# Kernel optimization log

Hardware: AMD Instinct MI355X
Metric: run time of the kernel (lower is better)

Reference implementation:

```python
import jax, jax.numpy as jnp
from jax import lax
import numpy as np

D_MODEL = 1024
BATCH = 4
SEQ = 4096
DEPTH = 2
DEC_BATCH = 8
DEC_SEQ = 32

CHUNK = 64
D_A = D_MODEL
CONV_A_W = 3
D_B = D_MODEL
CONV_B_W = 4
LRU_BLOCKS = 8
LRU_BW = D_B // LRU_BLOCKS
LRU_C = 8.0
D_C = D_MODEL
C_HEADS = 8
C_HD = D_C // C_HEADS
PEER_HEADS = 8
PEER_DQ = 256
PEER_DH = PEER_DQ // 2
N_KEYS = 128
N_EXPERTS = N_KEYS * N_KEYS
PEER_TOPK = 16
PEER_BLOCK = 128
ALPHA = (2.0 * DEPTH) ** 0.25
BETA = (8.0 * DEPTH) ** -0.25
LN_EPS = 1e-5
RMS_EPS = 1e-6
IN_SPLITS = (D_A, D_A, D_A, D_B, D_B, D_C, D_C, D_C, D_C, D_MODEL, D_MODEL, D_MODEL)
IN_COLS = sum(IN_SPLITS)


def layer_norm(x, g, b):
    xf = x.astype(jnp.float32)
    mu = jnp.mean(xf, axis=-1, keepdims=True)
    var = jnp.mean(jnp.square(xf - mu), axis=-1, keepdims=True)
    return ((xf - mu) * lax.rsqrt(var + LN_EPS) * g + b).astype(x.dtype)


def causal_dwconv(u, past, w):
    width = w.shape[0]
    t_len = u.shape[1]
    full = jnp.concatenate([past.astype(u.dtype), u], axis=1)
    y = sum(full[:, k:k + t_len] * w[k] for k in range(width))
    return y, full[:, full.shape[1] - (width - 1):]


def rg_lru(x, w_a, b_a, w_x, b_x, lam, h0):
    bsz, t_len, _ = x.shape
    xf = x.astype(jnp.float32)
    xb = xf.reshape(bsz, t_len, LRU_BLOCKS, LRU_BW)
    r = jax.nn.sigmoid(jnp.einsum('btni,nij->btnj', xb, w_a).reshape(bsz, t_len, D_B) + b_a)
    gi = jax.nn.sigmoid(jnp.einsum('btni,nij->btnj', xb, w_x).reshape(bsz, t_len, D_B) + b_x)
    log_a = -LRU_C * r * jax.nn.softplus(-lam.astype(jnp.float32))
    a = jnp.exp(log_a)
    u = jnp.sqrt(-jnp.expm1(2.0 * log_a)) * (gi * xf)
    u = u.at[:, 0].add(a[:, 0] * h0.astype(jnp.float32))

    def combine(left, right):
        a1, b1 = left
        a2, b2 = right
        return a1 * a2, a2 * b1 + b2

    _, h = lax.associative_scan(combine, (a, u), axis=1)
    return h.astype(x.dtype), h[:, -1].astype(x.dtype)


def hgrn2_chunk(s0, blk):
    q, k, v, logf = blk
    l_len = q.shape[1]
    b = jnp.cumsum(logf, axis=1)
    mask = jnp.tril(jnp.ones((l_len, l_len), dtype=bool))
    diff = b[:, :, None] - b[:, None, :]
    decay = jnp.exp(jnp.where(mask[None, :, :, None, None], diff, -jnp.inf))
    att = jnp.einsum('bthd,bshd,btshd->bhts', q, k, decay)
    o = (jnp.einsum('bthd,bhde->bthe', q * jnp.exp(b), s0)
         + jnp.einsum('bhts,bshe->bthe', att, v))
    b_last = b[:, -1]
    s_new = (jnp.exp(b_last)[..., None] * s0
             + jnp.einsum('bshd,bshe->bhde', k * jnp.exp(b_last[:, None] - b), v))
    return s_new, o


def hgrn2(q, k, v, logf, s0):
    bsz, t_len, nh, _ = q.shape
    l_len = min(CHUNK, t_len)
    n_chunks = t_len // l_len

    def to_chunks(t):
        return t.reshape(bsz, n_chunks, l_len, nh, t.shape[-1]).swapaxes(0, 1)

    s_t, o = lax.scan(hgrn2_chunk, s0, (to_chunks(q), to_chunks(k), to_chunks(v), to_chunks(logf)))
    o = o.swapaxes(0, 1).reshape(bsz, t_len, nh, o.shape[-1])
    return o, s_t


def peer_block(xt, wq, keys, u_tab, v_tab):
    n = xt.shape[0]
    q = (xt @ wq).reshape(n, PEER_HEADS, 2, PEER_DH)
    s = jnp.einsum('nhpd,hpkd->nhpk', q, keys).astype(jnp.float32)
    sv, si = lax.top_k(s, PEER_TOPK)
    cand = (sv[:, :, 0, :, None] + sv[:, :, 1, None, :]).reshape(n, PEER_HEADS, PEER_TOPK * PEER_TOPK)
    cid = (si[:, :, 0, :, None] * N_KEYS + si[:, :, 1, None, :]).reshape(n, PEER_HEADS, PEER_TOPK * PEER_TOPK)
    top_s, top_p = lax.top_k(cand, PEER_TOPK)
    expert = jnp.take_along_axis(cid, top_p, axis=-1)
    g = jax.nn.softmax(top_s, axis=-1)
    h = jax.nn.gelu(jnp.einsum('nd,nhkd->nhk', xt, u_tab[expert]), approximate=False)
    return jnp.einsum('nhk,nhkd->nd', (g * h).astype(xt.dtype), v_tab[expert])


def peer(x, wq, keys, u_tab, v_tab):
    bsz, t_len, d = x.shape
    n = bsz * t_len
    blk = PEER_BLOCK if n % PEER_BLOCK == 0 else n
    xt = x.reshape(n // blk, blk, d)
    out = lax.map(lambda t: peer_block(t, wq, keys, u_tab, v_tab), xt)
    return out.reshape(bsz, t_len, d)


def trunk_layer(x, past_a, past_b, h0, s0, lb, w_in, b_in, conv_a_w, conv_b_w, conv_b_b,
                lru_wa, lru_ba, lru_wx, lru_bx, lru_lambda, hgrn_norm_g, w_out_a, w_out_b,
                w_out_c, w_o, ln1_g, ln1_b, peer_wq, peer_keys, peer_u, peer_v, ln2_g, ln2_b):
    bsz, t_len, _ = x.shape
    z = x @ w_in + b_in
    split_points = np.cumsum(IN_SPLITS)[:-1].tolist()
    a_b, a_c, a_x, b_x, b_g, c_q, c_f, c_i, c_g, g_a, g_b, g_c = jnp.split(z, split_points, axis=-1)

    conv_a, new_a = causal_dwconv(a_c * a_x, past_a, conv_a_w)
    y_a = (a_b * conv_a) @ w_out_a

    conv_b, new_b = causal_dwconv(b_x, past_b, conv_b_w)
    lru_out, h_t = rg_lru(conv_b + conv_b_b, lru_wa, lru_ba, lru_wx, lru_bx, lru_lambda, h0)
    y_b = (jax.nn.gelu(b_g, approximate=False) * lru_out) @ w_out_b

    def heads(t):
        return t.astype(jnp.float32).reshape(bsz, t_len, C_HEADS, C_HD)

    lb_h = lb.reshape(C_HEADS, C_HD)
    f = lb_h + (1.0 - lb_h) * jax.nn.sigmoid(heads(c_f))
    o, s_t = hgrn2(jax.nn.silu(heads(c_q)), 1.0 - f, heads(c_i), jnp.log(f), s0.astype(jnp.float32))
    o = o * lax.rsqrt(jnp.mean(jnp.square(o), axis=-1, keepdims=True) + RMS_EPS) * hgrn_norm_g
    o = o * jax.nn.silu(heads(c_g))
    y_c = o.reshape(bsz, t_len, D_C).astype(x.dtype) @ w_out_c

    merged = jax.nn.sigmoid(g_a) * y_a + jax.nn.sigmoid(g_b) * y_b + jax.nn.sigmoid(g_c) * y_c
    x = layer_norm(ALPHA * x + merged @ w_o, ln1_g, ln1_b)
    x = layer_norm(ALPHA * x + peer(x, peer_wq, peer_keys, peer_u, peer_v), ln2_g, ln2_b)
    return x, new_a, new_b, h_t, s_t.astype(x.dtype)


def setup_inputs(seed: int = 0) -> dict:
    key = jax.random.key(seed)
    ks = jax.random.split(key, 32)
    nrm = jax.random.normal
    f32 = jnp.float32
    a0 = jax.random.uniform(ks[15], (DEPTH, D_B), f32, 0.9, 0.999)
    a_root = a0 ** (1.0 / LRU_C)
    lru_lambda = jnp.log(a_root) - jnp.log1p(-a_root)
    return {
        'x_prompt': nrm(ks[0], (BATCH, SEQ, D_MODEL), f32),
        'x_sample': nrm(ks[1], (DEC_BATCH, DEC_SEQ, D_MODEL), f32),
        'state_conv_a': nrm(ks[2], (DEPTH, DEC_BATCH, CONV_A_W - 1, D_A), f32),
        'state_conv_b': nrm(ks[3], (DEPTH, DEC_BATCH, CONV_B_W - 1, D_B), f32),
        'state_lru': 0.5 * nrm(ks[4], (DEPTH, DEC_BATCH, D_B), f32),
        'state_hgrn': 0.5 * nrm(ks[5], (DEPTH, DEC_BATCH, C_HEADS, C_HD, C_HD), f32),
        'w_in': nrm(ks[6], (DEPTH, D_MODEL, IN_COLS), f32) * D_MODEL ** -0.5,
        'b_in': 0.02 * nrm(ks[7], (DEPTH, IN_COLS), f32),
        'conv_a_w': nrm(ks[8], (DEPTH, CONV_A_W, D_A), f32) * CONV_A_W ** -0.5,
        'conv_b_w': nrm(ks[9], (DEPTH, CONV_B_W, D_B), f32) * CONV_B_W ** -0.5,
        'conv_b_b': 0.02 * nrm(ks[10], (DEPTH, D_B), f32),
        'lru_wa': nrm(ks[11], (DEPTH, LRU_BLOCKS, LRU_BW, LRU_BW), f32) * LRU_BW ** -0.5,
        'lru_ba': 0.02 * nrm(ks[12], (DEPTH, D_B), f32),
        'lru_wx': nrm(ks[13], (DEPTH, LRU_BLOCKS, LRU_BW, LRU_BW), f32) * LRU_BW ** -0.5,
        'lru_bx': 0.02 * nrm(ks[14], (DEPTH, D_B), f32),
        'lru_lambda': lru_lambda,
        'hgrn_lb_logits': 0.5 * nrm(ks[16], (DEPTH, D_C), f32),
        'hgrn_norm_g': 1.0 + 0.05 * nrm(ks[17], (DEPTH, C_HD), f32),
        'w_out_a': nrm(ks[18], (DEPTH, D_A, D_MODEL), f32) * D_A ** -0.5,
        'w_out_b': nrm(ks[19], (DEPTH, D_B, D_MODEL), f32) * D_B ** -0.5,
        'w_out_c': nrm(ks[20], (DEPTH, D_C, D_MODEL), f32) * D_C ** -0.5,
        'w_o': nrm(ks[21], (DEPTH, D_MODEL, D_MODEL), f32) * (BETA * D_MODEL ** -0.5),
        'ln1_g': 1.0 + 0.05 * nrm(ks[22], (DEPTH, D_MODEL), f32),
        'ln1_b': 0.02 * nrm(ks[23], (DEPTH, D_MODEL), f32),
        'peer_wq': nrm(ks[24], (DEPTH, D_MODEL, PEER_HEADS * PEER_DQ), f32) * D_MODEL ** -0.5,
        'peer_keys': nrm(ks[25], (DEPTH, PEER_HEADS, 2, N_KEYS, PEER_DH), f32) * PEER_DH ** -0.5,
        'peer_u': nrm(ks[26], (DEPTH, N_EXPERTS, D_MODEL), f32) * D_MODEL ** -0.5,
        'peer_v': nrm(ks[27], (DEPTH, N_EXPERTS, D_MODEL), f32) * (BETA * PEER_HEADS ** -0.5),
        'ln2_g': 1.0 + 0.05 * nrm(ks[28], (DEPTH, D_MODEL), f32),
        'ln2_b': 0.02 * nrm(ks[29], (DEPTH, D_MODEL), f32),
    }


def reference(x_prompt, x_sample, state_conv_a, state_conv_b, state_lru, state_hgrn,
              w_in, b_in, conv_a_w, conv_b_w, conv_b_b, lru_wa, lru_ba, lru_wx, lru_bx,
              lru_lambda, hgrn_lb_logits, hgrn_norm_g, w_out_a, w_out_b, w_out_c, w_o,
              ln1_g, ln1_b, peer_wq, peer_keys, peer_u, peer_v, ln2_g, ln2_b):
    p = jax.nn.softmax(hgrn_lb_logits.astype(jnp.float32), axis=0)
    lbs = jnp.cumsum(p, axis=0) - p[0]
    xp, xs = x_prompt, x_sample
    bp = xp.shape[0]
    pa_l, pb_l, ph_l, ps_l = [], [], [], []
    sa_l, sb_l, sh_l, ss_l = [], [], [], []
    for l in range(DEPTH):
        lp = (w_in[l], b_in[l], conv_a_w[l], conv_b_w[l], conv_b_b[l], lru_wa[l], lru_ba[l],
              lru_wx[l], lru_bx[l], lru_lambda[l], hgrn_norm_g[l], w_out_a[l], w_out_b[l],
              w_out_c[l], w_o[l], ln1_g[l], ln1_b[l], peer_wq[l], peer_keys[l], peer_u[l],
              peer_v[l], ln2_g[l], ln2_b[l])
        xp, pa, pb, ph, ps = trunk_layer(
            xp,
            jnp.zeros((bp, CONV_A_W - 1, D_A), xp.dtype),
            jnp.zeros((bp, CONV_B_W - 1, D_B), xp.dtype),
            jnp.zeros((bp, D_B), xp.dtype),
            jnp.zeros((bp, C_HEADS, C_HD, C_HD), xp.dtype),
            lbs[l], *lp)
        xs, sa, sb, sh, ss = trunk_layer(
            xs, state_conv_a[l], state_conv_b[l], state_lru[l], state_hgrn[l], lbs[l], *lp)
        pa_l.append(pa); pb_l.append(pb); ph_l.append(ph); ps_l.append(ps)
        sa_l.append(sa); sb_l.append(sb); sh_l.append(sh); ss_l.append(ss)
    return (xp, xs,
            jnp.stack(pa_l), jnp.stack(pb_l), jnp.stack(ph_l), jnp.stack(ps_l),
            jnp.stack(sa_l), jnp.stack(sb_l), jnp.stack(sh_l), jnp.stack(ss_l))
```

## Files before the change

### kernel.hip

```cpp
#include <hip/hip_runtime.h>
#include <hip/hip_bf16.h>
#include <hip/hip_cooperative_groups.h>
#include <cstdio>
namespace cg = cooperative_groups;

typedef unsigned short bfu;
using bf16x8 = __attribute__((ext_vector_type(8))) short;
using f32x4 = __attribute__((ext_vector_type(4))) float;
#define DEVI __device__ __forceinline__

constexpr float ALPHA = 1.41421356237f;
constexpr int NCOL = 12288;

constexpr size_t O_WIN = 0;
constexpr size_t O_WOA = O_WIN + 25165824;
constexpr size_t O_WOB = O_WOA + 2097152;
constexpr size_t O_WOC = O_WOB + 2097152;
constexpr size_t O_WO = O_WOC + 2097152;
constexpr size_t O_WQ = O_WO + 2097152;
constexpr size_t O_KEYS = O_WQ + 4194304;
constexpr size_t O_LRU = O_KEYS + 524288;
constexpr size_t O_UTB = O_LRU + 524288;
constexpr size_t O_VTB = O_UTB + 33554432;
constexpr size_t O_LBS = O_VTB + 33554432;
// ... 142 lines not shown
#define EPI_ROW (wr_ * 64 + m * 16 + fq_ * 4 + j)
#define EPI_COL (wc_ * 64 + n * 16 + fr_)

DEVI void transpose_tile(const float* __restrict__ src, bfu* __restrict__ dst, int R, int C, int r0, int c0, float* tile, int tid) {
  __syncthreads();
  {
    int tx = tid & 15, ty = tid >> 4;
#pragma unroll
    for (int i = 0; i < 4; ++i) {
      int r = ty + i * 16;
      float4 v = *reinterpret_cast<const float4*>(src + (long)(r0 + r) * C + c0 + tx * 4);
      float* tp = tile + r * 65 + tx * 4;
      tp[0] = v.x; tp[1] = v.y; tp[2] = v.z; tp[3] = v.w;
    }
  }
  __syncthreads();
  {
    int c = tid >> 2, rs = (tid & 3) * 16;
    unsigned pk[8];
#pragma unroll
    for (int i = 0; i < 8; ++i) {
      unsigned lo = f2b(tile[(rs + 2 * i) * 65 + c]);
      unsigned hi = f2b(tile[(rs + 2 * i + 1) * 65 + c]);
      pk[i] = lo | (hi << 16);
    }
    uint4* dp = reinterpret_cast<uint4*>(dst + (long)(c0 + c) * R + r0 + rs);
    dp[0] = make_uint4(pk[0], pk[1], pk[2], pk[3]);
    dp[1] = make_uint4(pk[4], pk[5], pk[6], pk[7]);
  }
}
DEVI void convert_chunk(const float* __restrict__ src, bfu* __restrict__ dst, int tid) {
  int o = tid * 8;
  float4 a = *reinterpret_cast<const float4*>(src + o);
  float4 b = *reinterpret_cast<const float4*>(src + o + 4);
  uint4 r;
  r.x = f2b(a.x) | ((unsigned)f2b(a.y) << 16);
  r.y = f2b(a.z) | ((unsigned)f2b(a.w) << 16);
  r.z = f2b(b.x) | ((unsigned)f2b(b.y) << 16);
  r.w = f2b(b.z) | ((unsigned)f2b(b.w) << 16);
  *reinterpret_cast<uint4*>(dst + o) = r;
}

typedef float f32x2 __attribute__((ext_vector_type(2)));
constexpr float U_SCALE = 64.f, V_SCALE = 8.f;
DEVI void convert_chunk_fp8(const float* __restrict__ src, unsigned char* __restrict__ dst, float scale, int tid) {
  int o = tid * 16;
  uint4 r;
  unsigned rr[4];
#pragma unroll
  for (int q = 0; q < 4; ++q) {
    float4 a = *reinterpret_cast<const float4*>(src + o + q * 4);
    int p = __builtin_amdgcn_cvt_pk_fp8_f32(a.x * scale, a.y * scale, 0, false);
    p = __builtin_amdgcn_cvt_pk_fp8_f32(a.z * scale, a.w * scale, p, true);
    rr[q] = (unsigned)p;
  }
  r = make_uint4(rr[0], rr[1], rr[2], rr[3]);
  *reinterpret_cast<uint4*>(dst + o) = r;
}

DEVI void phase_prep(const Params& P, int l, char* smem) {
  const int tid = ltid();
  char* ws = P.ws;
  float* tile = reinterpret_cast<float*>(smem);
  const int NT_WIN = 3072, NT_SQ = 256, NT_WQ = 512, NT_LRU = 64;
  const int T0 = NT_WIN, T1 = T0 + 4 * NT_SQ, T2 = T1 + NT_WQ, T3 = T2 + NT_LRU;
  const int C0 = T3 + 128, C1 = C0 + 4096, C2 = C1 + 4096;
  const int X0 = C2;
  const int L0 = X0 + (l == 0 ? 8 : 0);
  for (int id = blockIdx.x; id < L0; id += gridDim.x) {
    if (id < T0) {
      int tr = id / 192, tc = id % 192;
      transpose_tile(P.in[6] + (long)l * 1024 * 12288, (bfu*)(ws + O_WIN), 1024, 12288, tr * 64, tc * 64, tile, tid);
    } else if (id < T1) {
      int q = id - T0, w = q >> 8, t = q & 255;
      const float* src = P.in[18 + w] + (long)l * 1048576;
      bfu* dst = (bfu*)(ws + (w == 0 ? O_WOA : w == 1 ? O_WOB : w == 2 ? O_WOC : O_WO));
      transpose_tile(src, dst, 1024, 1024, (t >> 4) * 64, (t & 15) * 64, tile, tid);
    } else if (id < T2) {
      int q = id - T1;
      transpose_tile(P.in[24] + (long)l * 2097152, (bfu*)(ws + O_WQ), 1024, 2048, (q >> 5) * 64, (q & 31) * 64, tile, tid);
    } else if (id < T3) {
      int q = id - T2, mtx = q >> 2, t = q & 3, g = mtx >> 3, nb = mtx & 7;
      const float* src = P.in[g == 0 ? 11 : 13] + (long)l * 131072 + nb * 16384;
      transpose_tile(src, (bfu*)(ws + O_LRU) + mtx * 16384, 128, 128, (t >> 1) * 64, (t & 1) * 64, tile, tid);
    } else if (id < C0) {
      int q = id - T3;
      convert_chunk(P.in[25] + (long)l * 262144 + (long)q * 2048, (bfu*)(ws + O_KEYS) + (long)q * 2048, tid);
    } else if (id < C1) {
      int q = id - C0;
      convert_chunk_fp8(P.in[26] + (long)l * 16777216 + (long)q * 4096, (unsigned char*)(ws + O_UTB) + (long)q * 4096, U_SCALE, tid);
    } else if (id < C2) {
      int q = id - C1;
      convert_chunk_fp8(P.in[27] + (long)l * 16777216 + (long)q * 4096, (unsigned char*)(ws + O_VTB) + (long)q * 4096, V_SCALE, tid);
    } else {
      int q = id - X0;
      int c = (q & 3) * 256 + tid, ll = q >> 2;
      float a0 = P.in[16][c], a1 = P.in[16][1024 + c];
      float mx = fmaxf(a0, a1);
      float e0 = __expf(a0 - mx), e1 = __expf(a1 - mx);
      float p1 = e1 / (e0 + e1);
      float* lbs = (float*)(ws + O_LBS);
      lbs[ll * 1024 + c] = (ll == 0) ? 0.f : p1;
    }
  }
}

DEVI void phase_xcopy(const Params& P) {
  const int tid = ltid();
  bfu* xb = (bfu*)(P.ws + O_XB);
  for (int it = blockIdx.x; it < 16640; it += gridDim.x) {
    TokInfo ti = tokinfo(it);
    const float* src = ti.sample ? P.in[1] + (long)(ti.seq * 32 + ti.t) * 1024 : P.in[0] + (long)(ti.seq * 4096 + ti.t) * 1024;
    float* dst = xrow(P, it);
    int c = tid * 4;
    float4 v = *reinterpret_cast<const float4*>(src + c);
    *reinterpret_cast<float4*>(dst + c) = v;
    uint2 r;
    r.x = f2b(v.x) | ((unsigned)f2b(v.y) << 16);
    r.y = f2b(v.z) | ((unsigned)f2b(v.w) << 16);
    *reinterpret_cast<uint2*>(xb + (long)it * 1024 + c) = r;
  }
}

DEVI void phase_inproj(const Params& P, int l, int pass, char* smem) {
  const int tid = ltid();
  const int ntok = pass ? 8192 : 8448, base = pass ? 8448 : 0;
  const int nM = ntok / 128, nN = 96;
  const bfu* xb = (const bfu*)(P.ws + O_XB) + (long)base * 1024;
  const bfu* wT = (const bfu*)(P.ws + O_WIN);
  bfu* z = (bfu*)(P.ws + O_Z);
  const float* bin = P.in[7] + l * NCOL;
  for (int id = blockIdx.x; id < nM * nN; id += gridDim.x) {
    int pm, pn; tile_rc(id, nM, nN, pm, pn);
    f32x4 acc[4][4]; ZERO_ACC(acc);
    gemm_core(acc, xb + (long)pm * 128 * 1024, 1024, wT + (long)pn * 128 * 1024, 1024, 1024, smem, tid);
    EPI_LOOP {
      int row = pm * 128 + EPI_ROW, col = pn * 128 + EPI_COL;
      z[(long)row * NCOL + col] = f2b(acc[m][n][j] + bin[col]);
    }
  }
}

DEVI void load4bf(const bfu* p, float (&o)[4]) {
  uint2 v = *reinterpret_cast<const uint2*>(p);
  o[0] = __uint_as_float(v.x << 16); o[1] = __uint_as_float(v.x & 0xFFFF0000u);
  o[2] = __uint_as_float(v.y << 16); o[3] = __uint_as_float(v.y & 0xFFFF0000u);
}
DEVI void store4bf(bfu* p, const float (&v)[4]) {
  uint2 r;
  r.x = f2b(v[0]) | ((unsigned)f2b(v[1]) << 16);
  r.y = f2b(v[2]) | ((unsigned)f2b(v[3]) << 16);
  *reinterpret_cast<uint2*>(p) = r;
}
DEVI void mixab_row(const Params& P, int l, int base, int lt, int tid) {
  const int it = base + lt;
  const TokInfo ti = tokinfo(it);
  const int T = ti.sample ? 32 : 4096;
  const bfu* z = (const bfu*)(P.ws + O_Z);
  const int c = tid * 4;
  float pk[3][4];
#pragma unroll
  for (int k = 0; k < 3; ++k) {
    int tt = ti.t - 2 + k;
    if (tt >= 0) {
      const bfu* zr = z + (long)(lt - 2 + k) * NCOL;
      float ac[4], ax[4];
      load4bf(zr + 1024 + c, ac); load4bf(zr + 2048 + c, ax);
#pragma unroll
      for (int i = 0; i < 4; ++i) pk[k][i] = ac[i] * ax[i];
    } else if (ti.sample) {
      float4 v = *reinterpret_cast<const float4*>(P.in[2] + ((long)(l * 8 + ti.seq) * 2 + (tt + 2)) * 1024 + c);
      pk[k][0] = v.x; pk[k][1] = v.y; pk[k][2] = v.z; pk[k][3] = v.w;
    } else {
#pragma unroll
      for (int i = 0; i < 4; ++i) pk[k][i] = 0.f;
    }
  }
  {
    float ab[4], o[4];
    load4bf(z + (long)lt * NCOL + c, ab);
    const float* w = P.in[8] + (long)l * 3 * 1024 + c;
#pragma unroll
    for (int i = 0; i < 4; ++i) o[i] = ab[i] * (w[i] * pk[0][i] + w[1024 + i] * pk[1][i] + w[2048 + i] * pk[2][i]);
    store4bf((bfu*)(P.ws + O_UA) + (long)lt * 1024 + c, o);
    if (ti.t >= T - 2) {
      int r = ti.t - (T - 2);
      float* dst = ti.sample ? P.out + OUT_CAS + ((long)(l * 8 + ti.seq) * 2 + r) * 1024 + c
                             : P.out + OUT_CAP + ((long)(l * 4 + ti.seq) * 2 + r) * 1024 + c;
      *reinterpret_cast<float4*>(dst) = make_float4(pk[2][0], pk[2][1], pk[2][2], pk[2][3]);
    }
  }
  float xk[4][4];
#pragma unroll
  for (int k = 0; k < 4; ++k) {
    int tt = ti.t - 3 + k;
    if (tt >= 0) {
      load4bf(z + (long)(lt - 3 + k) * NCOL + 3072 + c, xk[k]);
    } else if (ti.sample) {
      float4 v = *reinterpret_cast<const float4*>(P.in[3] + ((long)(l * 8 + ti.seq) * 3 + (tt + 3)) * 1024 + c);
      xk[k][0] = v.x; xk[k][1] = v.y; xk[k][2] = v.z; xk[k][3] = v.w;
    } else {
#pragma unroll
      for (int i = 0; i < 4; ++i) xk[k][i] = 0.f;
    }
  }
  {
    const float* w = P.in[9] + (long)l * 4 * 1024 + c;
    const float* bb = P.in[10] + (long)l * 1024 + c;
    float o[4];
#pragma unroll
    for (int i = 0; i < 4; ++i)
      o[i] = w[i] * xk[0][i] + w[1024 + i] * xk[1][i] + w[2048 + i] * xk[2][i] + w[3072 + i] * xk[3][i] + bb[i];
    store4bf((bfu*)(P.ws + O_CB) + (long)lt * 1024 + c, o);
    if (ti.t >= T - 3) {
      int r = ti.t - (T - 3);
      float* dst = ti.sample ? P.out + OUT_CBS + ((long)(l * 8 + ti.seq) * 3 + r) * 1024 + c
                             : P.out + OUT_CBP + ((long)(l * 4 + ti.seq) * 3 + r) * 1024 + c;
      *reinterpret_cast<float4*>(dst) = make_float4(xk[3][0], xk[3][1], xk[3][2], xk[3][3]);
    }
  }
}

struct ChunkInfo { int lt0, L, sample, seqi, c; };
DEVI ChunkInfo chunkinfo(int ck) {
  ChunkInfo r;
  if (ck < 128) { r.seqi = ck >> 6; r.c = ck & 63; r.lt0 = r.seqi * 4096 + r.c * 64; r.L = 64; r.sample = 0; }
  else { r.seqi = ck - 128; r.c = 0; r.lt0 = 8192 + r.seqi * 32; r.L = 32; r.sample = 1; }
  return r;
}

DEVI void h1_item(const Params& P, int l, int ck, int h, char* smem, int tid) {
  const ChunkInfo ci = chunkinfo(ck);
  const int lane = tid & 63, w = tid >> 6, fr = lane & 15, fq = lane >> 4;
  bfu* VT = (bfu*)smem;
  bfu* KT = VT + 128 * 72;
  float* tots = (float*)(smem + 36864);
  float* decl = tots + 256;
  const int d = tid & 127, hf = tid >> 7, L = ci.L, Lh = L >> 1;
  const float lb = ((const float*)(P.ws + O_LBS))[l * 1024 + h * 128 + d];
  const bfu* Z = (const bfu*)(P.ws + O_Z);
  const bfu* zf = Z + (long)ci.lt0 * NCOL + 6 * 1024 + h * 128 + d;
  const bfu* zi = Z + (long)ci.lt0 * NCOL + 7 * 1024 + h * 128 + d;
  __syncthreads();
  float tot = 0.f;
#pragma unroll 8
  for (int s = hf * Lh; s < hf * Lh + Lh; ++s) {
    float f = lb + (1.f - lb) * sigmoidf_(b2f(zf[(long)s * NCOL]));
    tot += __logf(f);
  }
  tots[hf * 128 + d] = tot;
  __syncthreads();
  float run = hf ? 0.f : tots[128 + d];
#pragma unroll 8
  for (int s = hf * Lh + Lh - 1; s >= hf * Lh; --s) {
    float f = lb + (1.f - lb) * sigmoidf_(b2f(zf[(long)s * NCOL]));
    KT[d * 72 + s] = f2b((1.f - f) * __expf(run));
    VT[d * 72 + s] = zi[(long)s * NCOL];
    run += __logf(f);
  }
  if (L == 32) {
    for (int s = 32 + hf * 16; s < 48 + hf * 16; ++s) { KT[d * 72 + s] = 0; VT[d * 72 + s] = 0; }
  }
  if (hf == 0) {
    float dc = __expf(tots[d] + tots[128 + d]);
    decl[d] = dc;
    if (!ci.sample) ((float*)(P.ws + O_DEC))[((ci.seqi * 8 + h) * 64 + ci.c) * 128 + d] = dc;
  }
  __syncthreads();
  f32x4 acc[2][8];
#pragma unroll
  for (int mi = 0; mi < 2; ++mi)
#pragma unroll
    for (int n = 0; n < 8; ++n) acc[mi][n] = f32x4{0.f, 0.f, 0.f, 0.f};
#pragma unroll
  for (int kk = 0; kk < 2; ++kk) {
    bf16x8 a[2];
#pragma unroll
    for (int mi = 0; mi < 2; ++mi) a[mi] = *reinterpret_cast<const bf16x8*>(VT + ((2 * w + mi) * 16 + fr) * 72 + kk * 32 + fq * 8);
#pragma unroll
    for (int n = 0; n < 8; ++n) {
      bf16x8 b = *reinterpret_cast<const bf16x8*>(KT + (n * 16 + fr) * 72 + kk * 32 + fq * 8);
#pragma unroll
      for (int mi = 0; mi < 2; ++mi) acc[mi][n] = __builtin_amdgcn_mfma_f32_16x16x32_bf16(a[mi], b, acc[mi][n], 0, 0, 0);
    }
  }
  if (!ci.sample) {
    bfu* US = (bfu*)(P.ws + O_US) + ((long)((ci.seqi * 8 + h) * 64 + ci.c) << 14);
#pragma unroll
    for (int mi = 0; mi < 2; ++mi) {
      __builtin_amdgcn_sched_barrier(0);
      bfu* bp = US + ((2 * w + mi) * 16 + fq * 4) * 128 + fr;
#pragma unroll
      for (int n = 0; n < 8; ++n)
#pragma unroll
        for (int j = 0; j < 4; ++j) bp[j * 128 + n * 16] = f2b(acc[mi][n][j]);
    }
  } else {
    long sb = ((long)((l * 8 + ci.seqi) * 8 + h)) << 14;
    const float* S0 = P.in[5] + sb;
    float* So = P.out + OUT_HGS + sb;
#pragma unroll
    for (int mi = 0; mi < 2; ++mi)
#pragma unroll
      for (int n = 0; n < 8; ++n) {
        __builtin_amdgcn_sched_barrier(0);
        int e0 = (2 * w + mi) * 16 + fq * 4, dd = n * 16 + fr;
        float4 s0 = *reinterpret_cast<const float4*>(S0 + dd * 128 + e0);
        float dcl = decl[dd];
        float4 r;
        r.x = dcl * s0.x + acc[mi][n][0]; r.y = dcl * s0.y + acc[mi][n][1];
        r.z = dcl * s0.z + acc[mi][n][2]; r.w = dcl * s0.w + acc[mi][n][3];
        *reinterpret_cast<float4*>(So + dd * 128 + e0) = r;
      }
  }
}

DEVI void phase2(const Params& P, int l, int pass, char* smem) {
  const int tid = ltid();
  const int ntok = pass ? 8192 : 8448, base = pass ? 8448 : 0;
  const int nck = pass ? 128 : 136;
  const int nH = nck * 8;
  const int total = nH + ntok;
  for (int id = blockIdx.x; id < total; id += gridDim.x) {
    if (id < nH) h1_item(P, l, id >> 3, id & 7, smem, tid);
    else mixab_row(P, l, base, id - nH, tid);
  }
}

DEVI void gate_tile(const Params& P, int l, int pm, int q, char* smem, int tid) {
  const int nb = q >> 1, hb = q & 1;
  const bfu* cb = (const bfu*)(P.ws + O_CB);
  const bfu* A = cb + (long)pm * 128 * 1024 + nb * 128;
  const bfu* Wa = (const bfu*)(P.ws + O_LRU) + nb * 16384 + hb * 64 * 128;
  const bfu* Wx = Wa + 8 * 16384;
  float* au0 = (float*)(P.ws + O_AU);
  float* au1 = au0 + (long)8448 * 1024;
  const float* ba = P.in[12] + l * 1024;
  const float* bx = P.in[14] + l * 1024;
  const float* lam = P.in[15] + l * 1024;
  f32x4 acc[4][4]; ZERO_ACC(acc);
  gemm_core_t<1>(acc, A, 1024, Wa, 128, 128, smem, tid, Wx);
  const int wid = tid >> 6, lane = tid & 63, wr = wid >> 1, wc = wid & 1, fr = lane & 15, fq = lane >> 4;
#pragma unroll
  for (int n = 0; n < 2; ++n) {
    const int col = nb * 128 + hb * 64 + wc * 32 + n * 16 + fr;
    const float sp8 = -8.f * log1pf(__expf(-lam[col]));
    const float bav = ba[col], bxv = bx[col];
#pragma unroll
    for (int m = 0; m < 4; ++m) {
      __builtin_amdgcn_sched_barrier(0);
#pragma unroll
      for (int j = 0; j < 4; ++j) {
        const long row = pm * 128 + wr * 64 + m * 16 + fq * 4 + j;
        float r = sigmoidf_(acc[m][n][j] + bav);
        float gi = sigmoidf_(acc[m][n + 2][j] + bxv);
        float a = __expf(sp8 * r);
        float mult = sqrtf(fmaxf(1.f - a * a, 0.f));
        float xv = b2f(cb[row * 1024 + col]);
        au0[row * 1024 + col] = a;
        au1[row * 1024 + col] = mult * gi * xv;
      }
    }
  }
}
DEVI void h2_item(const Params& P, int l, int pass, int item, int tid) {
  const int sh = item >> 6, blk = item & 63;
  const int idx = blk * 256 + tid, e = idx >> 7, d = idx & 127;
  bfu* US = (bfu*)(P.ws + O_US) + ((long)sh * 64 << 14) + idx;
  const float* dec = (const float*)(P.ws + O_DEC) + (long)sh * 64 * 128 + d;
  float S = 0.f;
  for (int c0 = 0; c0 < 64; c0 += 8) {
    float u[8], dc[8];
#pragma unroll
    for (int i = 0; i < 8; ++i) { u[i] = b2f(US[(long)(c0 + i) << 14]); dc[i] = dec[(c0 + i) * 128]; }
#pragma unroll
    for (int i = 0; i < 8; ++i) { US[(long)(c0 + i) << 14] = f2b(S); S = dc[i] * S + u[i]; }
  }
  const int sl = sh >> 3, h = sh & 7, b = pass * 2 + sl;
  P.out[OUT_HGP + (((long)((l * 4 + b) * 8 + h)) << 14) + d * 128 + e] = S;
}
DEVI void phase3(const Params& P, int l, int pass, char* smem) {
  const int tid = ltid();
  const int ntok = pass ? 8192 : 8448;
  const int nG = (ntok / 128) * 16, nH2 = 1024;
  for (int id = blockIdx.x; id < nG + nH2; id += gridDim.x) {
    if (id < nG) gate_tile(P, l, id >> 4, id & 15, smem, tid);
    else h2_item(P, l, pass, id - nG, tid);
  }
}

DEVI void lsum_item(const Params& P, int tile, int cg4, int tid) {
  const int w = tid >> 6, lane = tid & 63;
  const int ch = (cg4 * 4 + w) * 64 + lane;
  const float* a0 = (const float*)(P.ws + O_AU) + (long)tile * 128 * 1024 + ch;
  const float* u0 = a0 + (long)8448 * 1024;
  float A = 1.f, H = 0.f;
  for (int r0 = 0; r0 < 128; r0 += 16) {
    float av[16], uv[16];
#pragma unroll
    for (int i = 0; i < 16; ++i) { av[i] = a0[(long)(r0 + i) * 1024]; uv[i] = u0[(long)(r0 + i) * 1024]; }
#pragma unroll
    for (int i = 0; i < 16; ++i) { H = av[i] * H + uv[i]; A *= av[i]; }
  }
  float* ls = (float*)(P.ws + O_LSUM) + (long)tile * 2048;
  ls[ch] = A; ls[1024 + ch] = H;
}

DEVI void h3_item(const Params& P, int l, int ck, int h, char* smem, int tid) {
  const ChunkInfo ci = chunkinfo(ck);
  const int lane = tid & 63, w = tid >> 6, fr = lane & 15, fq = lane >> 4;
  bfu* QT = (bfu*)smem;
  bfu* KT = QT + 64 * 136;
  bfu* AT = KT + 64 * 136;
  bfu* BS = AT + 64 * 72;
  float* bmid = (float*)(BS + 128 * 72);
  const int d = tid & 127, hf = tid >> 7, L = ci.L, Lh = L >> 1;
  const float lb = ((const float*)(P.ws + O_LBS))[l * 1024 + h * 128 + d];
  const bfu* Z = (const bfu*)(P.ws + O_Z);
  const bfu* zq = Z + (long)ci.lt0 * NCOL + 5 * 1024 + h * 128 + d;
  const bfu* zf = zq + 1024;
  const bfu* zi = zq + 2048;
  __syncthreads();
  if (hf == 0) {
    float rel = 0.f;
#pragma unroll 8
    for (int t = Lh - 1; t >= 0; --t) {
      float f = lb + (1.f - lb) * sigmoidf_(b2f(zf[(long)t * NCOL]));
      float q = siluf_(b2f(zq[(long)t * NCOL]));
      QT[t * 136 + d] = f2b(q * __expf(fminf(rel, 80.f)));
      KT[t * 136 + d] = f2b((1.f - f) * __expf(-rel));
      rel -= __logf(f);
    }
    bmid[d] = -rel;
  } else {
    float rel = 0.f;
#pragma unroll 8
    for (int t = Lh; t < L; ++t) {
      float f = lb + (1.f - lb) * sigmoidf_(b2f(zf[(long)t * NCOL]));
      float q = siluf_(b2f(zq[(long)t * NCOL]));
      rel += __logf(f);
      QT[t * 136 + d] = f2b(q * __expf(rel));
      KT[t * 136 + d] = f2b((1.f - f) * __expf(fminf(-rel, 80.f)));
    }
  }
  if (L == 32) {
    for (int t = 32 + hf * 16; t < 48 + hf * 16; ++t) { QT[t * 136 + d] = 0; KT[t * 136 + d] = 0; }
  }
#pragma unroll 8
  for (int s = hf * 32; s < hf * 32 + 32; ++s) BS[d * 72 + s] = (s < L) ? zi[(long)s * NCOL] : (bfu)0;
  __syncthreads();
  bf16x8 aq[4];
#pragma unroll
  for (int kk = 0; kk < 4; ++kk) aq[kk] = *reinterpret_cast<const bf16x8*>(QT + (16 * w + fr) * 136 + kk * 32 + fq * 8);
  {
    f32x4 sa[4];
#pragma unroll
    for (int n = 0; n < 4; ++n) sa[n] = f32x4{0.f, 0.f, 0.f, 0.f};
#pragma unroll
    for (int kk = 0; kk < 4; ++kk)
#pragma unroll
      for (int n = 0; n < 4; ++n) {
        bf16x8 bk = *reinterpret_cast<const bf16x8*>(KT + (n * 16 + fr) * 136 + kk * 32 + fq * 8);
        sa[n] = __builtin_amdgcn_mfma_f32_16x16x32_bf16(aq[kk], bk, sa[n], 0, 0, 0);
      }
#pragma unroll
    for (int n = 0; n < 4; ++n)
#pragma unroll
      for (int j = 0; j < 4; ++j) {
        int t = 16 * w + fq * 4 + j, s = n * 16 + fr;
        AT[t * 72 + s] = (s <= t) ? f2b(sa[n][j]) : (bfu)0;
      }
  }
  __syncthreads();
  f32x4 o[8];
#pragma unroll
  for (int n = 0; n < 8; ++n) o[n] = f32x4{0.f, 0.f, 0.f, 0.f};
#pragma unroll
  for (int kk = 0; kk < 2; ++kk) {
    bf16x8 a = *reinterpret_cast<const bf16x8*>(AT + (16 * w + fr) * 72 + kk * 32 + fq * 8);
#pragma unroll
    for (int n = 0; n < 8; ++n) {
      bf16x8 b = *reinterpret_cast<const bf16x8*>(BS + (n * 16 + fr) * 72 + kk * 32 + fq * 8);
      o[n] = __builtin_amdgcn_mfma_f32_16x16x32_bf16(a, b, o[n], 0, 0, 0);
    }
  }
#pragma unroll
  for (int sl = 0; sl < 2; ++sl) {
    __syncthreads();
    if (!ci.sample) {
      const bfu* src = (const bfu*)(P.ws + O_US) + ((long)((ci.seqi * 8 + h) * 64 + ci.c) << 14);
      int e2 = tid >> 1, dd0 = (tid & 1) * 32;
#pragma unroll
      for (int q4 = 0; q4 < 4; ++q4) {
        uint4 v = *reinterpret_cast<const uint4*>(src + e2 * 128 + sl * 64 + dd0 + q4 * 8);
        const float* bm = bmid + sl * 64 + dd0 + q4 * 8;
        unsigned vv[4] = {v.x, v.y, v.z, v.w};
        unsigned rr[4];
#pragma unroll
        for (int i = 0; i < 4; ++i) {
          float lo = __uint_as_float(vv[i] << 16) * __expf(bm[2 * i]);
          float hi = __uint_as_float(vv[i] & 0xFFFF0000u) * __expf(bm[2 * i + 1]);
          rr[i] = f2b(lo) | ((unsigned)f2b(hi) << 16);
        }
        *reinterpret_cast<uint4*>(BS + e2 * 72 + dd0 + q4 * 8) = make_uint4(rr[0], rr[1], rr[2], rr[3]);
      }
    } else {
      const float* S0 = P.in[5] + (((long)((l * 8 + ci.seqi) * 8 + h)) << 14);
#pragma unroll 4
      for (int dd = hf * 32; dd < hf * 32 + 32; ++dd)
        BS[d * 72 + dd] = f2b(S0[(sl * 64 + dd) * 128 + d] * __expf(bmid[sl * 64 + dd]));
    }
    __syncthreads();
#pragma unroll
    for (int kk = 0; kk < 2; ++kk) {
#pragma unroll
      for (int n = 0; n < 8; ++n) {
        bf16x8 b = *reinterpret_cast<const bf16x8*>(BS + (n * 16 + fr) * 72 + kk * 32 + fq * 8);
        o[n] = __builtin_amdgcn_mfma_f32_16x16x32_bf16(aq[sl * 2 + kk], b, o[n], 0, 0, 0);
      }
    }
  }
  float rinv[4];
#pragma unroll
  for (int j = 0; j < 4; ++j) {
    float ss = 0.f;
#pragma unroll
    for (int n = 0; n < 8; ++n) ss += o[n][j] * o[n][j];
    ss += __shfl_xor(ss, 1); ss += __shfl_xor(ss, 2); ss += __shfl_xor(ss, 4); ss += __shfl_xor(ss, 8);
    rinv[j] = rsqrtf(ss * (1.f / 128.f) + 1e-6f);
  }
  const float* ng = P.in[17] + l * 128;
  bfu* UC = (bfu*)(P.ws + O_UC);
#pragma unroll
  for (int n = 0; n < 8; ++n)
#pragma unroll
    for (int j = 0; j < 4; ++j) {
      int t = 16 * w + fq * 4 + j, e = n * 16 + fr;
      if (t < L) {
        float g = b2f(Z[(long)(ci.lt0 + t) * NCOL + 8 * 1024 + h * 128 + e]);
        UC[(long)(ci.lt0 + t) * 1024 + h * 128 + e] = f2b(o[n][j] * rinv[j] * ng[e] * siluf_(g));
      }
    }
}
DEVI void phase4(const Params& P, int l, int pass, char* smem) {
  const int tid = ltid();
  const int nck = pass ? 128 : 136;
  const int nH = nck * 8;
  const int nL = 64 * 4;
  for (int id = blockIdx.x; id < nH + nL; id += gridDim.x) {
    if (id < nH) h3_item(P, l, id >> 3, id & 7, smem, tid);
    else { int q = id - nH; lsum_item(P, q >> 2, q & 3, tid); }
  }
}

DEVI void phase5(const Params& P, int l, int pass) {
  const int tid = ltid();
  const int ntok = pass ? 8192 : 8448, base = pass ? 8448 : 0;
  const int nItems = (ntok / 128) * 4;
  const int w = tid >> 6, lane = tid & 63;
  const float* AU0 = (const float*)(P.ws + O_AU);
  const float* AU1 = AU0 + (long)8448 * 1024;
  const float* LS = (const float*)(P.ws + O_LSUM);
  const bfu* Z = (const bfu*)(P.ws + O_Z);
  bfu* UB = (bfu*)(P.ws + O_UB);
  for (int id = blockIdx.x; id < nItems; id += gridDim.x) {
    const int tile = id >> 2, ch = ((id & 3) * 4 + w) * 64 + lane;
    const int lt0 = tile * 128;
    const TokInfo t0 = tokinfo(base + lt0);
    float hcur = 0.f;
    if (!t0.sample) {
      int jf = tile - (t0.t >> 7);
#pragma unroll 4
      for (int i = jf; i < tile; ++i) hcur = LS[(long)i * 2048 + ch] * hcur + LS[(long)i * 2048 + 1024 + ch];
    }
    for (int r0 = 0; r0 < 128; r0 += 8) {
      float av[8], uv[8], gv[8];
#pragma unroll
      for (int i = 0; i < 8; ++i) {
        long row = lt0 + r0 + i;
        av[i] = AU0[row * 1024 + ch]; uv[i] = AU1[row * 1024 + ch];
        gv[i] = b2f(Z[row * NCOL + 4 * 1024 + ch]);
      }
#pragma unroll
      for (int i = 0; i < 8; ++i) {
        int r = r0 + i;
        if (t0.sample && (r & 31) == 0) hcur = P.in[4][(long)(l * 8 + t0.seq + (r >> 5)) * 1024 + ch];
        hcur = av[i] * hcur + uv[i];
        UB[(long)(lt0 + r) * 1024 + ch] = f2b(geluf_(gv[i]) * hcur);
        if (t0.sample && (r & 31) == 31) P.out[OUT_LRS + (long)(l * 8 + t0.seq + (r >> 5)) * 1024 + ch] = hcur;
      }
    }
    if (!t0.sample && t0.t + 128 == 4096) P.out[OUT_LRP + (long)(l * 4 + t0.seq) * 1024 + ch] = hcur;
  }
}

template <int BR>
DEVI void p6_branch(const Params& P, int pm, int pn, float* macc, char* smem, int tid) {
  asm volatile("" : "+s"(pm), "+s"(pn));
  const bfu* Z = (const bfu*)(P.ws + O_Z);
  bfu* M = (bfu*)(P.ws + O_CB);
  const bfu* A = (const bfu*)(P.ws + (BR == 0 ? O_UA : BR == 1 ? O_UB : O_UC)) + (long)pm * 128 * 1024;
  const bfu* B = (const bfu*)(P.ws + (BR == 0 ? O_WOA : BR == 1 ? O_WOB : O_WOC)) + (long)pn * 128 * 1024;
  f32x4 acc[4][4]; ZERO_ACC(acc);
  gemm_core(acc, A, 1024, B, 1024, 1024, smem, tid);
  EPI_LOOP {
    int row = pm * 128 + EPI_ROW, col = pn * 128 + EPI_COL;
    float g = sigmoidf_(b2f(Z[(long)row * NCOL + (9 + BR) * 1024 + col]));
    float v = g * acc[m][n][j];
    if (BR > 0) v += macc[(long)row * 1024 + col];
    if (BR < 2) macc[(long)row * 1024 + col] = v;
    else M[(long)row * 1024 + col] = f2b(v);
  }
}
DEVI void phase6(const Params& P, int l, int pass, char* smem) {
  const int tid = ltid();
  const int ntok = pass ? 8192 : 8448;
  const int nM = ntok / 128, nN = 8;
  const bfu* Z = (const bfu*)(P.ws + O_Z);
  bfu* M = (bfu*)(P.ws + O_CB);
  for (int id = blockIdx.x; id < nM * nN; id += gridDim.x) {
    int pm = id >> 3, pn = id & 7;
    float* macc = (float*)(P.ws + O_AU);
    p6_branch<0>(P, pm, pn, macc, smem, tid);
    p6_branch<1>(P, pm, pn, macc, smem, tid);
    p6_branch<2>(P, pm, pn, macc, smem, tid);
  }
}

DEVI void phase7(const Params& P, int l, int pass, char* smem) {
  const int tid = ltid();
  const int ntok = pass ? 8192 : 8448, base = pass ? 8448 : 0;
  const int nM = ntok / 128, nN = 8;
  const bfu* M = (const bfu*)(P.ws + O_CB);
  const bfu* W = (const bfu*)(P.ws + O_WO);
  float* pre = (float*)(P.ws + O_PRE);
  for (int id = blockIdx.x; id < nM * nN; id += gridDim.x) {
    int pm = id >> 3, pn = id & 7;
    f32x4 acc[4][4]; ZERO_ACC(acc);
    gemm_core(acc, M + (long)pm * 128 * 1024, 1024, W + (long)pn * 128 * 1024, 1024, 1024, smem, tid);
    EPI_LOOP {
      int row = pm * 128 + EPI_ROW, col = pn * 128 + EPI_COL;
      const float* xr = xrow(P, base + row);
      pre[(long)row * 1024 + col] = ALPHA * xr[col] + acc[m][n][j];
    }
  }
}

DEVI void phase8(const Params& P, int l, int pass) {
  const int tid = ltid();
  const int ntok = pass ? 8192 : 8448, base = pass ? 8448 : 0;
  const int w = tid >> 6, lane = tid & 63;
  const float* pre = (const float*)(P.ws + O_PRE);
  const float* g = P.in[22] + l * 1024;
  const float* b = P.in[23] + l * 1024;
  bfu* xb = (bfu*)(P.ws + O_XB);
  for (int id = blockIdx.x; id < ntok / 4; id += gridDim.x) {
    int lt = id * 4 + w, it = base + lt;
    const float* src = pre + (long)lt * 1024;
    float v[16];
#pragma unroll
    for (int q = 0; q < 4; ++q) {
      float4 t = *reinterpret_cast<const float4*>(src + q * 256 + lane * 4);
      v[q * 4] = t.x; v[q * 4 + 1] = t.y; v[q * 4 + 2] = t.z; v[q * 4 + 3] = t.w;
    }
    float s = 0.f;
#pragma unroll
    for (int i = 0; i < 16; ++i) s += v[i];
    float mu = wave_sum(s) * (1.f / 1024.f);
    float ss = 0.f;
#pragma unroll
    for (int i = 0; i < 16; ++i) { float dlt = v[i] - mu; ss += dlt * dlt; }
    float rs = rsqrtf(wave_sum(ss) * (1.f / 1024.f) + 1e-5f);
    float* xr = xrow(P, it);
#pragma unroll
    for (int q = 0; q < 4; ++q) {
      int c = q * 256 + lane * 4;
      float o[4];
#pragma unroll
      for (int i = 0; i < 4; ++i) o[i] = (v[q * 4 + i] - mu) * rs * g[c + i] + b[c + i];
      *reinterpret_cast<float4*>(xr + c) = make_float4(o[0], o[1], o[2], o[3]);
      store4bf(xb + (long)it * 1024 + c, o);
    }
  }
}

DEVI void phase9(const Params& P, int l, int pass, char* smem) {
  const int tid = ltid();
  const int ntok = pass ? 8192 : 8448, base = pass ? 8448 : 0;
  const int nM = ntok / 128, nN = 16;
  const bfu* xb = (const bfu*)(P.ws + O_XB) + (long)base * 1024;
  const bfu* W = (const bfu*)(P.ws + O_WQ);
  bfu* qp = (bfu*)(P.ws + O_QP);
// ... 392 lines not shown
```

Baseline: 5.860 ms.

## Stage HGRN gate inputs through LDS with vectorized loads and batch conv rows

The HGRN chunk kernels (h1 and h3) now load the f, i, q and gate columns of z with cooperative 16-byte row-wise loads into shared memory, transposing where needed. This replaces per-thread strided scalar loads of 2 bytes at an NCOL stride. The mixer A/B conv item now handles four consecutive tokens per work item, reusing overlapping history rows and conv weights across them. The costs are more shared memory in h1, scattered 2-byte LDS stores for the transpose, and extra registers per item.

New measurement: 5.330 ms. -9.0%, faster.

```diff
diff --git a/kernel.hip b/kernel.hip
--- a/kernel.hip
+++ b/kernel.hip
@@ -318,71 +318,84 @@
   r.y = f2b(v[2]) | ((unsigned)f2b(v[3]) << 16);
   *reinterpret_cast<uint2*>(p) = r;
 }
-DEVI void mixab_row(const Params& P, int l, int base, int lt, int tid) {
-  const int it = base + lt;
-  const TokInfo ti = tokinfo(it);
+DEVI void ld4f(const float* p, float (&o)[4]) {
+  float4 v = *reinterpret_cast<const float4*>(p);
+  o[0] = v.x; o[1] = v.y; o[2] = v.z; o[3] = v.w;
+}
+DEVI void mixab_row4(const Params& P, int l, int base, int lt0, int tid) {
+  const int it0 = base + lt0;
+  const TokInfo ti = tokinfo(it0);
   const int T = ti.sample ? 32 : 4096;
+  const int t0 = ti.t;
   const bfu* z = (const bfu*)(P.ws + O_Z);
   const int c = tid * 4;
-  float pk[3][4];
-#pragma unroll
-  for (int k = 0; k < 3; ++k) {
-    int tt = ti.t - 2 + k;
-    if (tt >= 0) {
-      const bfu* zr = z + (long)(lt - 2 + k) * NCOL;
-      float ac[4], ax[4];
-      load4bf(zr + 1024 + c, ac); load4bf(zr + 2048 + c, ax);
-#pragma unroll
-      for (int i = 0; i < 4; ++i) pk[k][i] = ac[i] * ax[i];
-    } else if (ti.sample) {
-      float4 v = *reinterpret_cast<const float4*>(P.in[2] + ((long)(l * 8 + ti.seq) * 2 + (tt + 2)) * 1024 + c);
-      pk[k][0] = v.x; pk[k][1] = v.y; pk[k][2] = v.z; pk[k][3] = v.w;
-    } else {
-#pragma unroll
-      for (int i = 0; i < 4; ++i) pk[k][i] = 0.f;
-    }
-  }
   {
-    float ab[4], o[4];
-    load4bf(z + (long)lt * NCOL + c, ab);
-    const float* w = P.in[8] + (long)l * 3 * 1024 + c;
-#pragma unroll
-    for (int i = 0; i < 4; ++i) o[i] = ab[i] * (w[i] * pk[0][i] + w[1024 + i] * pk[1][i] + w[2048 + i] * pk[2][i]);
-    store4bf((bfu*)(P.ws + O_UA) + (long)lt * 1024 + c, o);
-    if (ti.t >= T - 2) {
-      int r = ti.t - (T - 2);
-      float* dst = ti.sample ? P.out + OUT_CAS + ((long)(l * 8 + ti.seq) * 2 + r) * 1024 + c
-                             : P.out + OUT_CAP + ((long)(l * 4 + ti.seq) * 2 + r) * 1024 + c;
-      *reinterpret_cast<float4*>(dst) = make_float4(pk[2][0], pk[2][1], pk[2][2], pk[2][3]);
-    }
-  }
-  float xk[4][4];
-#pragma unroll
-  for (int k = 0; k < 4; ++k) {
-    int tt = ti.t - 3 + k;
-    if (tt >= 0) {
-      load4bf(z + (long)(lt - 3 + k) * NCOL + 3072 + c, xk[k]);
-    } else if (ti.sample) {
-      float4 v = *reinterpret_cast<const float4*>(P.in[3] + ((long)(l * 8 + ti.seq) * 3 + (tt + 3)) * 1024 + c);
-      xk[k][0] = v.x; xk[k][1] = v.y; xk[k][2] = v.z; xk[k][3] = v.w;
-    } else {
-#pragma unroll
-      for (int i = 0; i < 4; ++i) xk[k][i] = 0.f;
-    }
-  }
+    float pk[6][4], ab[4][4], wa[3][4];
+#pragma unroll
+    for (int k = 0; k < 6; ++k) {
+      const int tt = t0 - 2 + k;
+      if (tt >= 0) {
+        const bfu* zr = z + (long)(lt0 - 2 + k) * NCOL;
+        float ac[4], ax[4];
+        load4bf(zr + 1024 + c, ac); load4bf(zr + 2048 + c, ax);
+#pragma unroll
+        for (int i = 0; i < 4; ++i) pk[k][i] = ac[i] * ax[i];
+      } else if (ti.sample) {
+        ld4f(P.in[2] + ((long)(l * 8 + ti.seq) * 2 + (tt + 2)) * 1024 + c, pk[k]);
+      } else {
+#pragma unroll
+        for (int i = 0; i < 4; ++i) pk[k][i] = 0.f;
+      }
+    }
+#pragma unroll
+    for (int r = 0; r < 4; ++r) load4bf(z + (long)(lt0 + r) * NCOL + c, ab[r]);
+#pragma unroll
+    for (int k = 0; k < 3; ++k) ld4f(P.in[8] + (long)(l * 3 + k) * 1024 + c, wa[k]);
+#pragma unroll
+    for (int r = 0; r < 4; ++r) {
+      float o[4];
+#pragma unroll
+      for (int i = 0; i < 4; ++i) o[i] = ab[r][i] * (wa[0][i] * pk[r][i] + wa[1][i] * pk[r + 1][i] + wa[2][i] * pk[r + 2][i]);
+      store4bf((bfu*)(P.ws + O_UA) + (long)(lt0 + r) * 1024 + c, o);
+    }
+    if (t0 + 4 == T) {
+      float* ca = ti.sample ? P.out + OUT_CAS + (long)(l * 8 + ti.seq) * 2 * 1024 + c : P.out + OUT_CAP + (long)(l * 4 + ti.seq) * 2 * 1024 + c;
+#pragma unroll
+      for (int r = 0; r < 2; ++r)
+        *reinterpret_cast<float4*>(ca + r * 1024) = make_float4(pk[r + 4][0], pk[r + 4][1], pk[r + 4][2], pk[r + 4][3]);
+    }
+  }
+  __builtin_amdgcn_sched_barrier(0);
   {
-    const float* w = P.in[9] + (long)l * 4 * 1024 + c;
-    const float* bb = P.in[10] + (long)l * 1024 + c;
-    float o[4];
-#pragma unroll
-    for (int i = 0; i < 4; ++i)
-      o[i] = w[i] * xk[0][i] + w[1024 + i] * xk[1][i] + w[2048 + i] * xk[2][i] + w[3072 + i] * xk[3][i] + bb[i];
-    store4bf((bfu*)(P.ws + O_CB) + (long)lt * 1024 + c, o);
-    if (ti.t >= T - 3) {
-      int r = ti.t - (T - 3);
-      float* dst = ti.sample ? P.out + OUT_CBS + ((long)(l * 8 + ti.seq) * 3 + r) * 1024 + c
-                             : P.out + OUT_CBP + ((long)(l * 4 + ti.seq) * 3 + r) * 1024 + c;
-      *reinterpret_cast<float4*>(dst) = make_float4(xk[3][0], xk[3][1], xk[3][2], xk[3][3]);
+    float xk[7][4], wb[4][4], bb[4];
+#pragma unroll
+    for (int k = 0; k < 7; ++k) {
+      const int tt = t0 - 3 + k;
+      if (tt >= 0) {
+        load4bf(z + (long)(lt0 - 3 + k) * NCOL + 3072 + c, xk[k]);
+      } else if (ti.sample) {
+        ld4f(P.in[3] + ((long)(l * 8 + ti.seq) * 3 + (tt + 3)) * 1024 + c, xk[k]);
+      } else {
+#pragma unroll
+        for (int i = 0; i < 4; ++i) xk[k][i] = 0.f;
+      }
+    }
+#pragma unroll
+    for (int k = 0; k < 4; ++k) ld4f(P.in[9] + (long)(l * 4 + k) * 1024 + c, wb[k]);
+    ld4f(P.in[10] + (long)l * 1024 + c, bb);
+#pragma unroll
+    for (int r = 0; r < 4; ++r) {
+      float o2[4];
+#pragma unroll
+      for (int i = 0; i < 4; ++i)
+        o2[i] = wb[0][i] * xk[r][i] + wb[1][i] * xk[r + 1][i] + wb[2][i] * xk[r + 2][i] + wb[3][i] * xk[r + 3][i] + bb[i];
+      store4bf((bfu*)(P.ws + O_CB) + (long)(lt0 + r) * 1024 + c, o2);
+    }
+    if (t0 + 4 == T) {
+      float* cbp = ti.sample ? P.out + OUT_CBS + (long)(l * 8 + ti.seq) * 3 * 1024 + c : P.out + OUT_CBP + (long)(l * 4 + ti.seq) * 3 * 1024 + c;
+#pragma unroll
+      for (int r = 0; r < 3; ++r)
+        *reinterpret_cast<float4*>(cbp + r * 1024) = make_float4(xk[r + 4][0], xk[r + 4][1], xk[r + 4][2], xk[r + 4][3]);
     }
   }
 }
@@ -400,32 +413,58 @@
   const int lane = tid & 63, w = tid >> 6, fr = lane & 15, fq = lane >> 4;
   bfu* VT = (bfu*)smem;
   bfu* KT = VT + 128 * 72;
-  float* tots = (float*)(smem + 36864);
+  bfu* FS = KT + 128 * 72;
+  float* tots = (float*)(smem + 54272);
   float* decl = tots + 256;
   const int d = tid & 127, hf = tid >> 7, L = ci.L, Lh = L >> 1;
   const float lb = ((const float*)(P.ws + O_LBS))[l * 1024 + h * 128 + d];
   const bfu* Z = (const bfu*)(P.ws + O_Z);
-  const bfu* zf = Z + (long)ci.lt0 * NCOL + 6 * 1024 + h * 128 + d;
-  const bfu* zi = Z + (long)ci.lt0 * NCOL + 7 * 1024 + h * 128 + d;
+  const bfu* zfb = Z + (long)ci.lt0 * NCOL + 6 * 1024 + h * 128;
+  const bfu* zib = Z + (long)ci.lt0 * NCOL + 7 * 1024 + h * 128;
+  __syncthreads();
+  {
+    uint4 vf[4], vi[4];
+#pragma unroll
+    for (int q = 0; q < 4; ++q) {
+      const int idx = tid + 256 * q;
+      const int sr = (idx & 15) | (((idx >> 8) & 3) << 4), c16 = ((idx >> 4) & 3) | (((idx >> 6) & 3) << 2);
+      if (sr < L) {
+        vf[q] = *reinterpret_cast<const uint4*>(zfb + (long)sr * NCOL + c16 * 8);
+        vi[q] = *reinterpret_cast<const uint4*>(zib + (long)sr * NCOL + c16 * 8);
+      } else { vf[q] = make_uint4(0, 0, 0, 0); vi[q] = make_uint4(0, 0, 0, 0); }
+    }
+#pragma unroll
+    for (int q = 0; q < 4; ++q) {
+      const int idx = tid + 256 * q;
+      const int sr = (idx & 15) | (((idx >> 8) & 3) << 4), c16 = ((idx >> 4) & 3) | (((idx >> 6) & 3) << 2);
+      *reinterpret_cast<uint4*>(FS + sr * 136 + c16 * 8) = vf[q];
+      const unsigned vv[4] = {vi[q].x, vi[q].y, vi[q].z, vi[q].w};
+#pragma unroll
+      for (int i = 0; i < 4; ++i) {
+        VT[(c16 * 8 + 2 * i) * 72 + sr] = (bfu)(vv[i] & 0xFFFFu);
+        VT[(c16 * 8 + 2 * i + 1) * 72 + sr] = (bfu)(vv[i] >> 16);
+      }
+    }
+  }
   __syncthreads();
   float tot = 0.f;
 #pragma unroll 8
-  for (int s = hf * Lh; s < hf * Lh + Lh; ++s) {
-    float f = lb + (1.f - lb) * sigmoidf_(b2f(zf[(long)s * NCOL]));
+  for (int i = 0; i < Lh; ++i) {
+    float f = lb + (1.f - lb) * sigmoidf_(b2f(FS[(hf * Lh + i) * 136 + d]));
     tot += __logf(f);
   }
   tots[hf * 128 + d] = tot;
   __syncthreads();
   float run = hf ? 0.f : tots[128 + d];
 #pragma unroll 8
-  for (int s = hf * Lh + Lh - 1; s >= hf * Lh; --s) {
-    float f = lb + (1.f - lb) * sigmoidf_(b2f(zf[(long)s * NCOL]));
-    KT[d * 72 + s] = f2b((1.f - f) * __expf(run));
-    VT[d * 72 + s] = zi[(long)s * NCOL];
+  for (int i = Lh - 1; i >= 0; --i) {
+    const int sr = hf * Lh + i;
+    float f = lb + (1.f - lb) * sigmoidf_(b2f(FS[sr * 136 + d]));
+    KT[d * 72 + sr] = f2b((1.f - f) * __expf(run));
     run += __logf(f);
   }
   if (L == 32) {
-    for (int s = 32 + hf * 16; s < 48 + hf * 16; ++s) { KT[d * 72 + s] = 0; VT[d * 72 + s] = 0; }
+    for (int sr = 32 + hf * 16; sr < 48 + hf * 16; ++sr) KT[d * 72 + sr] = 0;
   }
   if (hf == 0) {
     float dc = __expf(tots[d] + tots[128 + d]);
@@ -486,10 +525,10 @@
   const int ntok = pass ? 8192 : 8448, base = pass ? 8448 : 0;
   const int nck = pass ? 128 : 136;
   const int nH = nck * 8;
-  const int total = nH + ntok;
+  const int total = nH + ntok / 4;
   for (int id = blockIdx.x; id < total; id += gridDim.x) {
     if (id < nH) h1_item(P, l, id >> 3, id & 7, smem, tid);
-    else mixab_row(P, l, base, id - nH, tid);
+    else mixab_row4(P, l, base, (id - nH) * 4, tid);
   }
 }
 
@@ -583,16 +622,42 @@
   const int d = tid & 127, hf = tid >> 7, L = ci.L, Lh = L >> 1;
   const float lb = ((const float*)(P.ws + O_LBS))[l * 1024 + h * 128 + d];
   const bfu* Z = (const bfu*)(P.ws + O_Z);
-  const bfu* zq = Z + (long)ci.lt0 * NCOL + 5 * 1024 + h * 128 + d;
-  const bfu* zf = zq + 1024;
-  const bfu* zi = zq + 2048;
+  const bfu* zqb = Z + (long)ci.lt0 * NCOL + 5 * 1024 + h * 128;
+  __syncthreads();
+  {
+    uint4 vq[4], vf[4], vi[4];
+#pragma unroll
+    for (int q = 0; q < 4; ++q) {
+      const int idx = tid + 256 * q;
+      const int sr = (idx & 15) | (((idx >> 8) & 3) << 4), c16 = ((idx >> 4) & 3) | (((idx >> 6) & 3) << 2);
+      if (sr < L) {
+        const bfu* rp = zqb + (long)sr * NCOL + c16 * 8;
+        vq[q] = *reinterpret_cast<const uint4*>(rp);
+        vf[q] = *reinterpret_cast<const uint4*>(rp + 1024);
+        vi[q] = *reinterpret_cast<const uint4*>(rp + 2048);
+      } else { vq[q] = make_uint4(0, 0, 0, 0); vf[q] = vq[q]; vi[q] = vq[q]; }
+    }
+#pragma unroll
+    for (int q = 0; q < 4; ++q) {
+      const int idx = tid + 256 * q;
+      const int sr = (idx & 15) | (((idx >> 8) & 3) << 4), c16 = ((idx >> 4) & 3) | (((idx >> 6) & 3) << 2);
+      *reinterpret_cast<uint4*>(QT + sr * 136 + c16 * 8) = vq[q];
+      *reinterpret_cast<uint4*>(KT + sr * 136 + c16 * 8) = vf[q];
+      const unsigned vv[4] = {vi[q].x, vi[q].y, vi[q].z, vi[q].w};
+#pragma unroll
+      for (int i = 0; i < 4; ++i) {
+        BS[(c16 * 8 + 2 * i) * 72 + sr] = (bfu)(vv[i] & 0xFFFFu);
+        BS[(c16 * 8 + 2 * i + 1) * 72 + sr] = (bfu)(vv[i] >> 16);
+      }
+    }
+  }
   __syncthreads();
   if (hf == 0) {
     float rel = 0.f;
 #pragma unroll 8
     for (int t = Lh - 1; t >= 0; --t) {
-      float f = lb + (1.f - lb) * sigmoidf_(b2f(zf[(long)t * NCOL]));
-      float q = siluf_(b2f(zq[(long)t * NCOL]));
+      float f = lb + (1.f - lb) * sigmoidf_(b2f(KT[t * 136 + d]));
+      float q = siluf_(b2f(QT[t * 136 + d]));
       QT[t * 136 + d] = f2b(q * __expf(fminf(rel, 80.f)));
       KT[t * 136 + d] = f2b((1.f - f) * __expf(-rel));
       rel -= __logf(f);
@@ -602,8 +667,8 @@
     float rel = 0.f;
 #pragma unroll 8
     for (int t = Lh; t < L; ++t) {
-      float f = lb + (1.f - lb) * sigmoidf_(b2f(zf[(long)t * NCOL]));
-      float q = siluf_(b2f(zq[(long)t * NCOL]));
+      float f = lb + (1.f - lb) * sigmoidf_(b2f(KT[t * 136 + d]));
+      float q = siluf_(b2f(QT[t * 136 + d]));
       rel += __logf(f);
       QT[t * 136 + d] = f2b(q * __expf(rel));
       KT[t * 136 + d] = f2b((1.f - f) * __expf(fminf(-rel, 80.f)));
@@ -612,8 +677,13 @@
   if (L == 32) {
     for (int t = 32 + hf * 16; t < 48 + hf * 16; ++t) { QT[t * 136 + d] = 0; KT[t * 136 + d] = 0; }
   }
-#pragma unroll 8
-  for (int s = hf * 32; s < hf * 32 + 32; ++s) BS[d * 72 + s] = (s < L) ? zi[(long)s * NCOL] : (bfu)0;
+  uint4 vg[4];
+#pragma unroll
+  for (int q = 0; q < 4; ++q) {
+    const int idx = tid + 256 * q;
+    const int sr = (idx & 15) | (((idx >> 8) & 3) << 4), c16 = ((idx >> 4) & 3) | (((idx >> 6) & 3) << 2);
+    vg[q] = (sr < L) ? *reinterpret_cast<const uint4*>(zqb + (long)sr * NCOL + 3072 + c16 * 8) : make_uint4(0, 0, 0, 0);
+  }
   __syncthreads();
   bf16x8 aq[4];
 #pragma unroll
@@ -638,6 +708,12 @@
       }
   }
   __syncthreads();
+#pragma unroll
+  for (int q = 0; q < 4; ++q) {
+    const int idx = tid + 256 * q;
+    const int sr = (idx & 15) | (((idx >> 8) & 3) << 4), c16 = ((idx >> 4) & 3) | (((idx >> 6) & 3) << 2);
+    *reinterpret_cast<uint4*>(QT + sr * 136 + c16 * 8) = vg[q];
+  }
   f32x4 o[8];
 #pragma unroll
   for (int n = 0; n < 8; ++n) o[n] = f32x4{0.f, 0.f, 0.f, 0.f};
@@ -703,7 +779,7 @@
     for (int j = 0; j < 4; ++j) {
       int t = 16 * w + fq * 4 + j, e = n * 16 + fr;
       if (t < L) {
-        float g = b2f(Z[(long)(ci.lt0 + t) * NCOL + 8 * 1024 + h * 128 + e]);
+        float g = b2f(QT[t * 136 + e]);
         UC[(long)(ci.lt0 + t) * 1024 + h * 128 + e] = f2b(o[n][j] * rinv[j] * ng[e] * siluf_(g));
       }
     }
```
